# Kernel tuning notes

Hardware: AMD Instinct MI355X
Metric: run time of the kernel (lower is better)

Reference implementation:

```python
"""Hybrid streaming-encoder trunk: parallel chunked band attention and an S5 diagonal state-space mixer, merged by sigmoid gates.

Inputs:
  x: (BATCH, SEQ, D_MODEL) float32 residual stream
  per-layer parameters stacked on a leading DEPTH axis
Output:
  (BATCH, SEQ, D_MODEL) float32, final-RMSNorm'd residual stream

Per layer:
  h = RMSNorm(x)
  [q,k,v,z_a | u,z_s | g_a,g_s] = h @ W_in            (one combined input projection)
  y_a = BandAttn(q,k,v) * silu(z_a) @ W_attn_out      (chunk + 8 previous chunks, rel-pos bias)
  y_s = GLU(gelu(S5(u))) * silu(z_s) @ W_ssm_out      (ZOH complex-diagonal SSM, associative scan)
  x = x + (sigmoid(g_a) * y_a + sigmoid(g_s) * y_s) @ W_out
Finally out = RMSNorm(x).
"""
import math
import jax, jax.numpy as jnp
from jax import lax
import numpy as np

D_MODEL = 1024
BATCH = 8
SEQ = 4096
DEPTH = 1

CHUNK = 64
LEFT_CHUNKS = 8
BAND_CHUNKS = LEFT_CHUNKS + 1
BAND = BAND_CHUNKS * CHUNK

N_HEADS = 8
HEAD_DIM = 64
ATTN_WIDTH = N_HEADS * HEAD_DIM
MAX_REL = 128
N_REL = CHUNK + MAX_REL
ATTN_SCALE = 1.0 / math.sqrt(HEAD_DIM)
NEG_INF = -1e30

SSM_WIDTH = 512
SSM_GROUP = 16
SSM_GROUPS = SSM_WIDTH // SSM_GROUP
SSM_STATE = 64
DT_MIN = 0.001
DT_MAX = 0.1

NORM_EPS = 1e-6
IN_COLS = 4 * ATTN_WIDTH + 2 * SSM_WIDTH + 2 * D_MODEL
SPLITS = list(np.cumsum([ATTN_WIDTH, ATTN_WIDTH, ATTN_WIDTH, ATTN_WIDTH, SSM_WIDTH, SSM_WIDTH, D_MODEL])[:])


def rms_norm(x, gain):
    xf = x.astype(jnp.float32)
    inv = lax.rsqrt(jnp.mean(xf * xf, axis=-1, keepdims=True) + NORM_EPS)
    return (xf * inv * gain.astype(jnp.float32)).astype(x.dtype)


def band_attention(q, k, v, rel_bias):
    """q,k,v: (B, L, H, Dh); rel_bias: (H, N_REL). Each chunk attends to itself and the 8 previous chunks."""
    b, l, h, dh = q.shape
    nc = l // CHUNK
    qc = q.reshape(b, nc, CHUNK, h, dh)
    kc = k.reshape(b, nc, CHUNK, h, dh)
    vc = v.reshape(b, nc, CHUNK, h, dh)
    pad = ((0, 0), (LEFT_CHUNKS, 0), (0, 0), (0, 0), (0, 0))
    kp = jnp.pad(kc, pad)
    vp = jnp.pad(vc, pad)
    k_band = jnp.stack([kp[:, j:j + nc] for j in range(BAND_CHUNKS)], axis=2).reshape(b, nc, BAND, h, dh)
    v_band = jnp.stack([vp[:, j:j + nc] for j in range(BAND_CHUNKS)], axis=2).reshape(b, nc, BAND, h, dh)
    scores = jnp.einsum("bnqhd,bnkhd->bnhqk", qc, k_band,
                        preferred_element_type=jnp.float32) * ATTN_SCALE
    qi = jnp.arange(CHUNK)[:, None] + LEFT_CHUNKS * CHUNK
    kp_idx = jnp.arange(BAND)[None, :]
    rel = jnp.clip(qi - kp_idx, -(CHUNK - 1), MAX_REL) + (CHUNK - 1)
    bias = rel_bias.astype(jnp.float32)[:, rel]
    key_chunk = jnp.arange(nc)[:, None] - LEFT_CHUNKS + (jnp.arange(BAND) // CHUNK)[None, :]
    valid = (key_chunk >= 0)[None, :, None, None, :]
    scores = jnp.where(valid, scores + bias[None, None], NEG_INF)
    probs = jax.nn.softmax(scores, axis=-1).astype(v.dtype)
    out = jnp.einsum("bnhqk,bnkhd->bnqhd", probs, v_band)
    return out.reshape(b, l, h * dh)


def _complex_linear_combine(e1, e2):
    a1r, a1i, b1r, b1i = e1
    a2r, a2i, b2r, b2i = e2
    ar = a2r * a1r - a2i * a1i
    ai = a2r * a1i + a2i * a1r
    br = a2r * b1r - a2i * b1i + b2r
    bi = a2r * b1i + a2i * b1r + b2i
    return ar, ai, br, bi


def s5_ssm(u, a_re, a_im, log_dt, b_re, b_im, c_re, c_im, d_skip):
    """u: (B, L, SSM_WIDTH). Groups of SSM_GROUP channels drive one SSM_STATE-dim complex diagonal state."""
    bsz, l, _ = u.shape
    f32 = jnp.float32
    uf = u.astype(f32).reshape(bsz, l, SSM_GROUPS, SSM_GROUP)
    lam_re = a_re.astype(f32)
    lam_im = a_im.astype(f32)
    dt = jnp.exp(log_dt.astype(f32))[:, None]
    mag = jnp.exp(lam_re * dt)
    ab_re = mag * jnp.cos(lam_im * dt)
    ab_im = mag * jnp.sin(lam_im * dt)
    n_re = ab_re - 1.0
    n_im = ab_im
    den = lam_re * lam_re + lam_im * lam_im
    f_re = ((n_re * lam_re + n_im * lam_im) / den)[..., None]
    f_im = ((n_im * lam_re - n_re * lam_im) / den)[..., None]
    br_ = b_re.astype(f32)
    bi_ = b_im.astype(f32)
    bb_re = f_re * br_ - f_im * bi_
    bb_im = f_re * bi_ + f_im * br_
    bu_re = jnp.einsum("blgc,gpc->blgp", uf, bb_re)
    bu_im = jnp.einsum("blgc,gpc->blgp", uf, bb_im)
    a_r = jnp.broadcast_to(ab_re, bu_re.shape)
    a_i = jnp.broadcast_to(ab_im, bu_im.shape)
    _, _, h_re, h_im = lax.associative_scan(_complex_linear_combine, (a_r, a_i, bu_re, bu_im), axis=1)
    y = (jnp.einsum("blgp,gcp->blgc", h_re, c_re.astype(f32))
         - jnp.einsum("blgp,gcp->blgc", h_im, c_im.astype(f32)))
    y = y.reshape(bsz, l, SSM_WIDTH) + d_skip.astype(f32) * uf.reshape(bsz, l, SSM_WIDTH)
    return y.astype(u.dtype)


def setup_inputs(seed: int = 0) -> dict:
    key = jax.random.key(seed)
    ks = jax.random.split(key, 20)
    f32 = jnp.float32
    x = jax.random.normal(ks[0], (BATCH, SEQ, D_MODEL), f32)
    norm_gain = 1.0 + 0.02 * jax.random.normal(ks[1], (DEPTH, D_MODEL), f32)
    w_in = jax.random.normal(ks[2], (DEPTH, D_MODEL, IN_COLS), f32) * D_MODEL ** -0.5
    rel_bias = 0.1 * jax.random.normal(ks[3], (DEPTH, N_HEADS, N_REL), f32)
    n_idx = jnp.arange(SSM_STATE, dtype=f32)[None, None, :]
    ssm_a_re = -0.5 + 0.01 * jax.random.normal(ks[4], (DEPTH, SSM_GROUPS, SSM_STATE), f32)
    ssm_a_im = math.pi * n_idx + 0.01 * jax.random.normal(ks[5], (DEPTH, SSM_GROUPS, SSM_STATE), f32)
    ssm_log_dt = jax.random.uniform(ks[6], (DEPTH, SSM_GROUPS), f32,
                                    minval=math.log(DT_MIN), maxval=math.log(DT_MAX))
    b_scale = (2.0 * SSM_GROUP) ** -0.5
    ssm_b_re = jax.random.normal(ks[7], (DEPTH, SSM_GROUPS, SSM_STATE, SSM_GROUP), f32) * b_scale
    ssm_b_im = jax.random.normal(ks[8], (DEPTH, SSM_GROUPS, SSM_STATE, SSM_GROUP), f32) * b_scale
    c_scale = (2.0 * SSM_STATE) ** -0.5
    ssm_c_re = jax.random.normal(ks[9], (DEPTH, SSM_GROUPS, SSM_GROUP, SSM_STATE), f32) * c_scale
    ssm_c_im = jax.random.normal(ks[10], (DEPTH, SSM_GROUPS, SSM_GROUP, SSM_STATE), f32) * c_scale
    ssm_d = jax.random.normal(ks[11], (DEPTH, SSM_WIDTH), f32)
    w_glu = jax.random.normal(ks[12], (DEPTH, SSM_WIDTH, 2 * SSM_WIDTH), f32) * SSM_WIDTH ** -0.5
    b_glu = 0.01 * jax.random.normal(ks[13], (DEPTH, 2 * SSM_WIDTH), f32)
    w_attn_out = jax.random.normal(ks[14], (DEPTH, ATTN_WIDTH, D_MODEL), f32) * ATTN_WIDTH ** -0.5
    w_ssm_out = jax.random.normal(ks[15], (DEPTH, SSM_WIDTH, D_MODEL), f32) * SSM_WIDTH ** -0.5
    gate_bias = 0.01 * jax.random.normal(ks[16], (DEPTH, 2 * D_MODEL), f32)
    w_out = jax.random.normal(ks[17], (DEPTH, D_MODEL, D_MODEL), f32) * D_MODEL ** -0.5
    final_gain = 1.0 + 0.02 * jax.random.normal(ks[18], (D_MODEL,), f32)
    return {"x": x, "norm_gain": norm_gain, "w_in": w_in, "rel_bias": rel_bias,
            "ssm_a_re": ssm_a_re, "ssm_a_im": ssm_a_im, "ssm_log_dt": ssm_log_dt,
            "ssm_b_re": ssm_b_re, "ssm_b_im": ssm_b_im, "ssm_c_re": ssm_c_re, "ssm_c_im": ssm_c_im,
            "ssm_d": ssm_d, "w_glu": w_glu, "b_glu": b_glu, "w_attn_out": w_attn_out,
            "w_ssm_out": w_ssm_out, "gate_bias": gate_bias, "w_out": w_out, "final_gain": final_gain}


def reference(x, norm_gain, w_in, rel_bias, ssm_a_re, ssm_a_im, ssm_log_dt, ssm_b_re, ssm_b_im,
              ssm_c_re, ssm_c_im, ssm_d, w_glu, b_glu, w_attn_out, w_ssm_out, gate_bias, w_out,
              final_gain):
    bsz, l, _ = x.shape
    for layer in range(DEPTH):
        h = rms_norm(x, norm_gain[layer])
        proj = h @ w_in[layer]
        q, k, v, z_a, u, z_s, g_a, g_s = jnp.split(proj, SPLITS, axis=-1)
        g_a = g_a + gate_bias[layer, :D_MODEL]
        g_s = g_s + gate_bias[layer, D_MODEL:]
        heads = lambda t: t.reshape(bsz, l, N_HEADS, HEAD_DIM)
        y_a = band_attention(heads(q), heads(k), heads(v), rel_bias[layer])
        y_a = (y_a * jax.nn.silu(z_a)) @ w_attn_out[layer]
        y_s = s5_ssm(u, ssm_a_re[layer], ssm_a_im[layer], ssm_log_dt[layer], ssm_b_re[layer],
                     ssm_b_im[layer], ssm_c_re[layer], ssm_c_im[layer], ssm_d[layer])
        y_s = jax.nn.gelu(y_s)
        glu_a, glu_b = jnp.split(y_s @ w_glu[layer] + b_glu[layer], 2, axis=-1)
        y_s = glu_a * jax.nn.sigmoid(glu_b)
        y_s = (y_s * jax.nn.silu(z_s)) @ w_ssm_out[layer]
        merged = jax.nn.sigmoid(g_a) * y_a + jax.nn.sigmoid(g_s) * y_s
        x = x + merged @ w_out[layer]
    return rms_norm(x, final_gain)
```

## Files before the change

kernel.hip:

```cpp
#include <hip/hip_runtime.h>
#include <hip/hip_cooperative_groups.h>
#include <cstdio>
#include <cstdint>
namespace cg = cooperative_groups;

#define LAS __attribute__((address_space(3)))
typedef unsigned short bf16_t;
typedef short bf16x8 __attribute__((ext_vector_type(8)));
typedef short s16x4 __attribute__((ext_vector_type(4)));
typedef float f32x2 __attribute__((ext_vector_type(2)));
typedef float f32x4 __attribute__((ext_vector_type(4)));
typedef float f32x16 __attribute__((ext_vector_type(16)));
typedef unsigned u32x2 __attribute__((ext_vector_type(2)));
typedef unsigned u32x4 __attribute__((ext_vector_type(4)));
typedef __bf16 bf16x2_t __attribute__((ext_vector_type(2)));

constexpr int M_TOK = 32768, DM = 1024, NIN = 5120, SEQ = 4096, NBATCH = 8;
constexpr int C_Q = 0, C_K = 512, C_V = 1024, C_ZA = 1536, C_U = 2048, C_ZS = 2560, C_GA = 3072, C_GS = 4096;
constexpr float NORM_EPS = 1e-6f;
constexpr float LOG2E = 1.4426950408889634f;
constexpr size_t MiB = 1u << 20;
constexpr size_t WS_WIN = 0, WS_WGLU = 10 * MiB, WS_WAO = 11 * MiB, WS_WSO = 12 * MiB, WS_WOUT = 13 * MiB, WS_SSQ = 15 * MiB;
constexpr size_t WS_XN = 32 * MiB;
constexpr size_t WS_PROJ = 96 * MiB;
constexpr size_t WS_END = 416 * MiB;
constexpr int LDS_BYTES = 147456;
constexpr int NWAVES = 8;

__device__ __forceinline__ unsigned cvtpk(float lo, float hi) { f32x2 v = {lo, hi}; bf16x2_t b = __builtin_convertvector(v, bf16x2_t); return __builtin_bit_cast(unsigned, b); }
__device__ __forceinline__ float bflo(unsigned w) { return __uint_as_float(w << 16); }
__device__ __forceinline__ float bfhi(unsigned w) { return __uint_as_float(w & 0xffff0000u); }
__device__ __forceinline__ float sigm(float x) { return __builtin_amdgcn_rcpf(1.f + __builtin_amdgcn_exp2f(-LOG2E * x)); }
__device__ __forceinline__ float silu_f(float x) { return x * sigm(x); }
__device__ __forceinline__ float gelu_tanh_f(float x) { return x * sigm(1.5957691216057308f * (x + 0.044715f * x * x * x)); }
__device__ __forceinline__ float wave_sum(float v) {
#pragma unroll
    for (int o = 1; o < 64; o <<= 1) v += __shfl_xor(v, o);
    return v;
}

namespace pg8 {
constexpr int BM = 256, BK = 64, HALF = 128, HTB = HALF * BK * 2, STAGE_BYTES = 8 * HTB, NXCD = 8, WGM = 8;
__host__ __device__ __forceinline__ int lds_byte(int r, int c) { const int st = (r >> 4) * 2 + (c >> 5), rr = r & 15, cc = c & 31, ob = rr * 64 + cc * 2; return st * 1024 + (ob ^ (((ob >> 9) & 1) << 5)); }
__host__ __device__ __forceinline__ void stage_rc(int b, int& R, int& C) { const int st = b / 1024, sb = b % 1024, swz = sb ^ (((sb >> 9) & 1) << 5); R = (st >> 1) * 16 + swz / 64; C = (st & 1) * 32 + (swz % 64) / 2; }
__host__ __device__ __forceinline__ int perm32(int rho) { const int n = rho >> 4, i = rho & 15; return 8 * (i >> 2) + 4 * n + (i & 3); }

struct Unit { int pm, pn, z; };
struct Gemm { const bf16_t* A0; const bf16_t* A1; const bf16_t* B0; const bf16_t* B1; int lda, K; };

struct StaticOrder {
    int nM, nN, nwg, G, c, nz;
    __device__ void init(int M, int N, int G_, int c_, int nz_) { nM = M / BM; nN = N / BM; nwg = nM * nN; G = G_; c = c_; nz = nz_; }
    __device__ bool next(int i, Unit& u) const {
        const int ti = (nz == 2) ? (i >> 1) : i; u.z = (nz == 2) ? (i & 1) : 0;
        const long L = (long)ti * G + c; if (L >= nwg) return false;
        int wgid = (int)L; { const int q = nwg / NXCD, r = nwg % NXCD, xcd = wgid % NXCD, off = wgid / NXCD; wgid = (xcd < r ? xcd * (q + 1) : r * (q + 1) + (xcd - r) * q) + off; }
        const int nig = WGM * nN, gid = wgid / nig, fm = gid * WGM, gsz = (nM - fm) < WGM ? (nM - fm) : WGM;
        u.pm = fm + ((wgid % nig) % gsz); u.pn = (wgid % nig) / gsz; return true;
    }
};

template <class Epi>
__device__ __forceinline__ void gemm_phase(LAS unsigned char* lds, const Gemm g, const StaticOrder& S, const Epi& E) {
    int tid = threadIdx.x; asm volatile("" : "+v"(tid));
    const int wid = __builtin_amdgcn_readfirstlane(tid >> 6), lane = tid & 63, wr = wid >> 2, wc = wid & 3, fr = lane & 15, fq = lane >> 4;
    const int K = g.K, nt = K / BK, lda = g.lda;
    unsigned voffA[2], voffB[2];
#pragma unroll
    for (int i = 0; i < 2; ++i) { int R, C; stage_rc(tid * 16 + i * 8192, R, C); const int Rb = (R & ~31) + perm32(R & 31);
        voffA[i] = (unsigned)(R * lda + C) * 2u; voffB[i] = (unsigned)(Rb * K + C) * 2u; }
    const size_t kstep = (size_t)(BK * 2);
    const size_t hstepA = (size_t)HALF * lda * 2, tstepA = 2 * hstepA;
    const size_t hstepB = (size_t)HALF * K * 2, tstepB = 2 * hstepB;
    const unsigned ldsw = (unsigned)wid * 1024u;
    const int aoff = lds_byte(wr * 64 + fr, fq * 8), boff = lds_byte(wc * 32 + fr, fq * 8);
#define PG8_SA(b, h) (((b) * 2 + (h)) * HTB)
#define PG8_SB(b, h) ((4 + (b) * 2 + (h)) * HTB)
#define PG8_STAGE(bufoff, gbase, voff) do { _Pragma("unroll") for (int _i = 0; _i < 2; ++_i) \
        __builtin_amdgcn_global_load_lds((const unsigned*)((const char*)(gbase) + (voff)[_i]), (LAS unsigned*)(lds + (bufoff) + ldsw + _i * 8192), 16, 0, 0); } while (0)
#define PG8_LDA(dst, b, h) do { _Pragma("unroll") for (int m = 0; m < 4; ++m) _Pragma("unroll") for (int k = 0; k < 2; ++k) dst[m][k] = *(const LAS bf16x8*)(lds + PG8_SA(b, h) + aoff + m * 2048 + k * 1024); } while (0)
#define PG8_LDB(dst, b, h) do { _Pragma("unroll") for (int n = 0; n < 2; ++n) _Pragma("unroll") for (int k = 0; k < 2; ++k) dst[n][k] = *(const LAS bf16x8*)(lds + PG8_SB(b, h) + boff + n * 2048 + k * 1024); } while (0)
#define PG8_MMA(ai, bj, At, Bt) do { __builtin_amdgcn_s_setprio(1); _Pragma("unroll") for (int m = 0; m < 4; ++m) _Pragma("unroll") for (int n = 0; n < 2; ++n) _Pragma("unroll") for (int k = 0; k < 2; ++k) \
        acc[ai][bj][m][n] = __builtin_amdgcn_mfma_f32_16x16x32_bf16(Bt[n][k], At[m][k], acc[ai][bj][m][n], 0, 0, 0); __builtin_amdgcn_s_setprio(0); } while (0)
#define PG8_WAIT_V(n) asm volatile("s_waitcnt vmcnt(" #n ")" ::: "memory")
#define PG8_WAIT_L(n) asm volatile("s_waitcnt lgkmcnt(" #n ")" ::: "memory")
#define PG8_BAR __builtin_amdgcn_s_barrier()
#define PG8_SCHED __builtin_amdgcn_sched_barrier(0)
    Unit cur, nxt; int ui = 0;
    if (!S.next(0, cur)) return;
    f32x4 acc[2][2][4][2];
#pragma unroll
    for (int a = 0; a < 2; ++a)
#pragma unroll
        for (int b = 0; b < 2; ++b)
#pragma unroll
            for (int m = 0; m < 4; ++m)
#pragma unroll
                for (int n = 0; n < 2; ++n) acc[a][b][m][n] = (f32x4){0.f, 0.f, 0.f, 0.f};
    bf16x8 At[4][2], B0[2][2], B1[2][2];
    const char* cA = (const char*)(cur.z ? g.A1 : g.A0) + (size_t)cur.pm * tstepA; const char* cB = (const char*)(cur.z ? g.B1 : g.B0) + (size_t)cur.pn * tstepB;
    PG8_STAGE(PG8_SB(0, 0), cB, voffB); PG8_STAGE(PG8_SB(0, 1), cB + hstepB, voffB); PG8_STAGE(PG8_SA(0, 0), cA, voffA); PG8_STAGE(PG8_SA(0, 1), cA + hstepA, voffA);
    if (wr == 1) PG8_BAR;
    PG8_WAIT_V(2); PG8_BAR;
    PG8_STAGE(PG8_SB(1, 0), cB + kstep, voffB); PG8_STAGE(PG8_SA(1, 0), cA + kstep, voffA); PG8_STAGE(PG8_SB(1, 1), cB + hstepB + kstep, voffB);
    PG8_WAIT_V(6); PG8_BAR;
    for (;;) {
        const bool has_next = S.next(ui + 1, nxt);
        const char* nA = has_next ? (const char*)(nxt.z ? g.A1 : g.A0) + (size_t)nxt.pm * tstepA : cA; const char* nB = has_next ? (const char*)(nxt.z ? g.B1 : g.B0) + (size_t)nxt.pn * tstepB : cB;
        for (int t = 0; t < nt; t += 2) {
            const bool last = (t == nt - 2);
// ... 150 lines not shown
    s = (q == 0) ? sp : (q == 1) ? cp : (q == 2) ? -sp : -cp;
    c = (q == 0) ? cp : (q == 1) ? -sp : (q == 2) ? -cp : sp;
}
struct SsmIn { const float *a_re, *a_im, *log_dt, *b_re, *b_im, *c_re, *c_im, *d; };
constexpr int SSM_HROW = 272;
constexpr int SSM_HTILE = 32 * SSM_HROW;
constexpr int SSM_E_OFF = NWAVES * SSM_HTILE;

__device__ __forceinline__ void ssm_unit(int b, int g, bf16_t* PROJ, const SsmIn& si, LAS unsigned char* lds, int wave, int lane) {
    asm volatile("" : "+v"(lane));
    const int n = lane & 31, hi = lane >> 5;
    const float dt = expf(si.log_dt[g]);
    float ar[2], ai[2], fre[2], fim[2];
#pragma unroll
    for (int s = 0; s < 2; ++s) { const int p = 32 * s + n;
        const float lre = si.a_re[g * 64 + p], lim = si.a_im[g * 64 + p];
        const float xx = lre * dt, th = lim * dt;
        const float em1 = xx * (1.f + xx * 0.5f * (1.f + xx * (1.f / 3.f) * (1.f + xx * 0.25f * (1.f + xx * 0.2f * (1.f + xx * (1.f / 6.f) * (1.f + xx * (1.f / 7.f)))))));
        const float mag = 1.f + em1;
        float sn, cs, sh, ch; sincos_acc(th, sn, cs); sincos_acc(0.5f * th, sh, ch);
        const float cm1 = -2.f * sh * sh;
        ar[s] = mag * cs; ai[s] = mag * sn;
        const float nre = em1 * cs + cm1, nim = mag * sn, den = lre * lre + lim * lim;
        fre[s] = (nre * lre + nim * lim) / den; fim[s] = (nim * lre - nre * lim) / den; }
    bf16x8 Bf[4];
#pragma unroll
    for (int s = 0; s < 2; ++s) { const int p = 32 * s + n; const float* br = si.b_re + ((size_t)(g * 64 + p)) * 16 + 8 * hi; const float* bi = si.b_im + ((size_t)(g * 64 + p)) * 16 + 8 * hi;
        float vr[8], vi[8];
#pragma unroll
        for (int j = 0; j < 8; ++j) { const float r_ = br[j], i_ = bi[j]; vr[j] = fre[s] * r_ - fim[s] * i_; vi[j] = fre[s] * i_ + fim[s] * r_; }
        u32x4 wr_, wi_; wr_.x = cvtpk(vr[0], vr[1]); wr_.y = cvtpk(vr[2], vr[3]); wr_.z = cvtpk(vr[4], vr[5]); wr_.w = cvtpk(vr[6], vr[7]);
        wi_.x = cvtpk(vi[0], vi[1]); wi_.y = cvtpk(vi[2], vi[3]); wi_.z = cvtpk(vi[4], vi[5]); wi_.w = cvtpk(vi[6], vi[7]);
        Bf[2 * s] = __builtin_bit_cast(bf16x8, wr_); Bf[2 * s + 1] = __builtin_bit_cast(bf16x8, wi_); }
    bf16x8 Cf[4];
    { const int c = lane & 15, q4 = lane >> 4;
#pragma unroll
        for (int ks = 0; ks < 4; ++ks) { float v[8];
#pragma unroll
            for (int j = 0; j < 8; ++j) { const int np = 8 * ks + 2 * q4 + (j >> 2), cb = j & 3; const int p = np + 32 * (cb >> 1);
                v[j] = (cb & 1) ? -si.c_im[((size_t)(g * 16 + c)) * 64 + p] : si.c_re[((size_t)(g * 16 + c)) * 64 + p]; }
            u32x4 w; w.x = cvtpk(v[0], v[1]); w.y = cvtpk(v[2], v[3]); w.z = cvtpk(v[4], v[5]); w.w = cvtpk(v[6], v[7]);
            Cf[ks] = __builtin_bit_cast(bf16x8, w); } }
    const int rho = n, ho = (rho >> 2) & 1, rr = (rho & 3) + 4 * (rho >> 3);
    bf16_t* ubase = PROJ + ((size_t)b * SEQ + 256 * (2 * wave + ho) + rr) * NIN + C_U + 16 * g + 8 * hi;
    LAS float* E = (LAS float*)(lds + SSM_E_OFF);
    const f32x16 z16 = {0.f, 0.f, 0.f, 0.f, 0.f, 0.f, 0.f, 0.f, 0.f, 0.f, 0.f, 0.f, 0.f, 0.f, 0.f, 0.f};
    float hre[2] = {0.f, 0.f}, him[2] = {0.f, 0.f};
    {
        bf16x8 uf = *(const bf16x8*)ubase;
        for (int blk = 0; blk < 16; ++blk) {
            bf16x8 ufn = uf; if (blk < 15) ufn = *(const bf16x8*)(ubase + (size_t)(16 * (blk + 1)) * NIN);
            f32x16 a4[4];
#pragma unroll
            for (int cb = 0; cb < 4; ++cb) a4[cb] = __builtin_amdgcn_mfma_f32_32x32x16_bf16(uf, Bf[cb], z16, 0, 0, 0);
#pragma unroll
            for (int r = 0; r < 16; ++r) {
#pragma unroll
                for (int s = 0; s < 2; ++s) { const float tr = fmaf(-ai[s], him[s], a4[2 * s][r]), ti = fmaf(ai[s], hre[s], a4[2 * s + 1][r]);
                    hre[s] = fmaf(ar[s], hre[s], tr); him[s] = fmaf(ar[s], him[s], ti); } }
            uf = ufn;
        }
        const int ss = 2 * wave + hi;
        E[ss * 128 + 0 * 32 + n] = hre[0]; E[ss * 128 + 1 * 32 + n] = him[0]; E[ss * 128 + 2 * 32 + n] = hre[1]; E[ss * 128 + 3 * 32 + n] = him[1];
    }
    __syncthreads();
    {
        float pr[2], pi[2];
#pragma unroll
        for (int s = 0; s < 2; ++s) { pr[s] = ar[s]; pi[s] = ai[s];
#pragma unroll
            for (int i = 0; i < 8; ++i) { const float t = pr[s] * pr[s] - pi[s] * pi[s]; pi[s] = 2.f * pr[s] * pi[s]; pr[s] = t; } }
        const int ss = 2 * wave + hi;
        hre[0] = hre[1] = him[0] = him[1] = 0.f;
        for (int k = 0; k < 15; ++k) { if (k < ss) {
#pragma unroll
                for (int s = 0; s < 2; ++s) { const float er = E[k * 128 + (2 * s) * 32 + n], ei = E[k * 128 + (2 * s + 1) * 32 + n];
                    const float t = pr[s] * hre[s] - pi[s] * him[s] + er; him[s] = pr[s] * him[s] + pi[s] * hre[s] + ei; hre[s] = t; } } }
    }
    {
        LAS unsigned char* Ht = lds + wave * SSM_HTILE;
        const int tk = lane & 15, q4 = lane >> 4;
        f32x4 dsk = *(const f32x4*)(si.d + 16 * g + 4 * q4);
        bf16x8 uf = *(const bf16x8*)ubase;
        for (int blk = 0; blk < 16; ++blk) {
            bf16x8 ufn = uf; if (blk < 15) ufn = *(const bf16x8*)(ubase + (size_t)(16 * (blk + 1)) * NIN);
            f32x16 a4[4];
#pragma unroll
            for (int cb = 0; cb < 4; ++cb) a4[cb] = __builtin_amdgcn_mfma_f32_32x32x16_bf16(uf, Bf[cb], z16, 0, 0, 0);
#pragma unroll
            for (int r = 0; r < 16; ++r) {
#pragma unroll
                for (int s = 0; s < 2; ++s) { const float tr = fmaf(-ai[s], him[s], a4[2 * s][r]), ti = fmaf(ai[s], hre[s], a4[2 * s + 1][r]);
                    hre[s] = fmaf(ar[s], hre[s], tr); him[s] = fmaf(ar[s], him[s], ti); }
                u32x2 w; w.x = cvtpk(hre[0], him[0]); w.y = cvtpk(hre[1], him[1]);
                *(LAS u32x2*)(Ht + (16 * hi + r) * SSM_HROW + 8 * n) = w; }
            asm volatile("s_waitcnt lgkmcnt(0)" ::: "memory");
#pragma unroll
            for (int tb = 0; tb < 2; ++tb) {
                f32x4 y = {0.f, 0.f, 0.f, 0.f};
#pragma unroll
                for (int ks = 0; ks < 4; ++ks) { const bf16x8 hb = *(const LAS bf16x8*)(Ht + (16 * tb + tk) * SSM_HROW + (32 * ks + 8 * q4) * 2);
                    y = __builtin_amdgcn_mfma_f32_16x16x32_bf16(Cf[ks], hb, y, 0, 0, 0); }
                bf16_t* up = PROJ + ((size_t)b * SEQ + 256 * (2 * wave + tb) + 16 * blk + tk) * NIN + C_U + 16 * g + 4 * q4;
                const u32x2 uu = *(const u32x2*)up;
                const float y0 = gelu_tanh_f(y[0] + dsk[0] * bflo(uu.x)), y1 = gelu_tanh_f(y[1] + dsk[1] * bfhi(uu.x));
                const float y2 = gelu_tanh_f(y[2] + dsk[2] * bflo(uu.y)), y3 = gelu_tanh_f(y[3] + dsk[3] * bfhi(uu.y));
                u32x2 w; w.x = cvtpk(y0, y1); w.y = cvtpk(y2, y3);
                *(u32x2*)up = w;
            }
            asm volatile("s_waitcnt lgkmcnt(0)" ::: "memory");
            uf = ufn;
        }
    }
    __syncthreads();
}

constexpr int ATT_WAVE_LDS = 2 * 4096 + 1024;
__device__ __forceinline__ void attn_build_table(const float* rel_bias, int h, LAS unsigned char* wl, int lane) {
    LAS float* T = (LAS float*)(wl + 8192);
    const float c0 = rel_bias[h * 192 + 191];
#pragma unroll
    for (int i = 0; i < 4; ++i) { const int idx = lane + 64 * i; T[idx] = (idx < 191) ? (rel_bias[h * 192 + idx] - c0) * LOG2E : 0.f; }
    asm volatile("s_waitcnt lgkmcnt(0)" ::: "memory");
}
__device__ __forceinline__ void attn_unit(int b, int nchunk, int h, bf16_t* PROJ, LAS unsigned char* wl, int lane) {
    asm volatile("" : "+v"(lane));
    const int q32 = lane & 31, hi = lane >> 5;
    const LAS float* T = (const LAS float*)(wl + 8192);
    const size_t tok0 = (size_t)b * SEQ + (size_t)nchunk * 64;
    bf16x8 qf[2][4];
#pragma unroll
    for (int qb = 0; qb < 2; ++qb)
#pragma unroll
        for (int ds = 0; ds < 4; ++ds) qf[qb][ds] = *(const bf16x8*)(PROJ + (tok0 + 32 * qb + q32) * NIN + C_Q + h * 64 + 16 * ds + 8 * hi);
    f32x16 o[2][2];
#pragma unroll
    for (int db = 0; db < 2; ++db)
#pragma unroll
        for (int qb = 0; qb < 2; ++qb)
#pragma unroll
            for (int r = 0; r < 16; ++r) o[db][qb][r] = 0.f;
    float mrun[2] = {-1e30f, -1e30f}, lrun[2] = {0.f, 0.f};
    const int j0 = (nchunk < 8) ? (8 - nchunk) : 0;
    const int t0 = 2 * j0;
#define KTOK(t) ((size_t)b * SEQ + (size_t)(nchunk - 8 + ((t) >> 1)) * 64 + 32 * ((t) & 1))
    bf16x8 kf[4]; u32x4 vch[4];
    { const size_t kt = KTOK(t0);
#pragma unroll
        for (int ds = 0; ds < 4; ++ds) kf[ds] = *(const bf16x8*)(PROJ + (kt + q32) * NIN + C_K + h * 64 + 16 * ds + 8 * hi);
#pragma unroll
        for (int i = 0; i < 4; ++i) { const int cc = lane + 64 * i, key = cc >> 3, c8 = cc & 7; vch[i] = *(const u32x4*)(PROJ + (kt + key) * NIN + C_V + h * 64 + 8 * c8); }
#pragma unroll
        for (int i = 0; i < 4; ++i) { const int cc = lane + 64 * i, key = cc >> 3, c8 = cc & 7; *(LAS u32x4*)(wl + (t0 & 1) * 4096 + (c8 >> 2) * 2048 + key * 64 + (c8 & 3) * 16) = vch[i]; }
    }
    const int gI = lane >> 4, li = lane & 15, qrow = li >> 2, pp = li & 3;
    const int vtr_off = (4 * hi + qrow) * 64 + (16 * (gI & 1) + 4 * pp) * 2;
    for (int t = t0; t < 18; ++t) {
        bf16x8 kfn[4];
        const bool more = (t + 1 < 18);
        if (more) { const size_t kt = KTOK(t + 1);
#pragma unroll
            for (int ds = 0; ds < 4; ++ds) kfn[ds] = *(const bf16x8*)(PROJ + (kt + q32) * NIN + C_K + h * 64 + 16 * ds + 8 * hi);
#pragma unroll
            for (int i = 0; i < 4; ++i) { const int cc = lane + 64 * i, key = cc >> 3, c8 = cc & 7; vch[i] = *(const u32x4*)(PROJ + (kt + key) * NIN + C_V + h * 64 + 8 * c8); }
        } else {
#pragma unroll
            for (int ds = 0; ds < 4; ++ds) kfn[ds] = kf[ds];
        }
        const int j = t >> 1, kb = t & 1;
        f32x16 s[2];
        if (j >= 6) {
#pragma unroll
            for (int qb = 0; qb < 2; ++qb) { const int base = 32 * qb + q32 - 32 * kb - 4 * hi + 64 * (8 - j) + 63;
#pragma unroll
                for (int r = 0; r < 16; ++r) s[qb][r] = T[base - ((r & 3) + 8 * (r >> 2))]; }
        } else {
#pragma unroll
            for (int qb = 0; qb < 2; ++qb)
#pragma unroll
                for (int r = 0; r < 16; ++r) s[qb][r] = 0.f;
        }
#pragma unroll
        for (int ds = 0; ds < 4; ++ds)
#pragma unroll
            for (int qb = 0; qb < 2; ++qb) s[qb] = __builtin_amdgcn_mfma_f32_32x32x16_bf16(kf[ds], qf[qb][ds], s[qb], 0, 0, 0);
        bf16x8 pf[2][2];
#pragma unroll
        for (int qb = 0; qb < 2; ++qb) {
            float mx = s[qb][0];
#pragma unroll
            for (int r = 1; r < 16; ++r) mx = fmaxf(mx, s[qb][r]);
            mx = fmaxf(mx, __shfl_xor(mx, 32));
            const float mnew = fmaxf(mrun[qb], mx);
            const float alpha = __builtin_amdgcn_exp2f(mrun[qb] - mnew);
            mrun[qb] = mnew;
            float ls = 0.f;
#pragma unroll
            for (int r = 0; r < 16; ++r) { const float p = __builtin_amdgcn_exp2f(s[qb][r] - mnew); s[qb][r] = p; ls += p; }
            lrun[qb] = lrun[qb] * alpha + ls;
#pragma unroll
            for (int db = 0; db < 2; ++db)
#pragma unroll
                for (int r = 0; r < 16; ++r) o[db][qb][r] *= alpha;
#pragma unroll
            for (int s2 = 0; s2 < 2; ++s2) { u32x4 w; w.x = cvtpk(s[qb][8 * s2 + 0], s[qb][8 * s2 + 1]); w.y = cvtpk(s[qb][8 * s2 + 2], s[qb][8 * s2 + 3]);
                w.z = cvtpk(s[qb][8 * s2 + 4], s[qb][8 * s2 + 5]); w.w = cvtpk(s[qb][8 * s2 + 6], s[qb][8 * s2 + 7]); pf[qb][s2] = __builtin_bit_cast(bf16x8, w); }
        }
        asm volatile("s_waitcnt lgkmcnt(0)" ::: "memory");
        { LAS unsigned char* vb = wl + (t & 1) * 4096 + vtr_off;
#pragma unroll
            for (int db = 0; db < 2; ++db)
#pragma unroll
                for (int s2 = 0; s2 < 2; ++s2) {
                    const s16x4 lo = __builtin_bit_cast(s16x4, __builtin_amdgcn_ds_read_tr16_b64_v4i16((LAS s16x4*)(vb + db * 2048 + (16 * s2) * 64)));
                    const s16x4 hh = __builtin_bit_cast(s16x4, __builtin_amdgcn_ds_read_tr16_b64_v4i16((LAS s16x4*)(vb + db * 2048 + (16 * s2 + 8) * 64)));
                    const bf16x8 vf = {lo[0], lo[1], lo[2], lo[3], hh[0], hh[1], hh[2], hh[3]};
#pragma unroll
                    for (int qb = 0; qb < 2; ++qb) o[db][qb] = __builtin_amdgcn_mfma_f32_32x32x16_bf16(vf, pf[qb][s2], o[db][qb], 0, 0, 0);
                } }
        asm volatile("s_waitcnt lgkmcnt(0)" ::: "memory");
        if (more) {
#pragma unroll
            for (int i = 0; i < 4; ++i) { const int cc = lane + 64 * i, key = cc >> 3, c8 = cc & 7; *(LAS u32x4*)(wl + ((t + 1) & 1) * 4096 + (c8 >> 2) * 2048 + key * 64 + (c8 & 3) * 16) = vch[i]; }
        }
#pragma unroll
        for (int ds = 0; ds < 4; ++ds) kf[ds] = kfn[ds];
    }
#undef KTOK
#pragma unroll
    for (int qb = 0; qb < 2; ++qb) {
        const float lt = lrun[qb] + __shfl_xor(lrun[qb], 32);
        const float inv = 1.0f / lt;
        bf16_t* rowp = PROJ + (tok0 + 32 * qb + q32) * NIN + h * 64;
#pragma unroll
        for (int db = 0; db < 2; ++db)
#pragma unroll
            for (int g4 = 0; g4 < 4; ++g4) { const int d0 = 32 * db + 8 * g4 + 4 * hi;
                const u32x2 za = *(const u32x2*)(rowp + C_ZA + d0);
                u32x2 w; w.x = cvtpk(o[db][qb][4 * g4 + 0] * inv * bflo(za.x), o[db][qb][4 * g4 + 1] * inv * bfhi(za.x));
                w.y = cvtpk(o[db][qb][4 * g4 + 2] * inv * bflo(za.y), o[db][qb][4 * g4 + 3] * inv * bfhi(za.y));
                *(u32x2*)(rowp + C_Q + d0) = w; }
    }
    asm volatile("s_waitcnt lgkmcnt(0)" ::: "memory");
}

struct Args {
    const float* in[19]; float* out; unsigned char* ws;
};

__global__ void __launch_bounds__(NWAVES * 64, 2) fwd_megakernel(Args a) {
    extern __shared__ __attribute__((aligned(16))) unsigned char lds_raw[];
    LAS unsigned char* lds = (LAS unsigned char*)lds_raw;
    cg::grid_group grid = cg::this_grid();
    const int tid = threadIdx.x, lane = tid & 63, wave = __builtin_amdgcn_readfirstlane(tid >> 6);
    const int G = gridDim.x, bx = blockIdx.x;
    const int vcu = (G % 8 == 0) ? (bx % 8) * (G / 8) + bx / 8 : bx;
    unsigned char* ws = a.ws;
    const float* x = a.in[0];
    bf16_t* WinT = (bf16_t*)(ws + WS_WIN); bf16_t* WgluT = (bf16_t*)(ws + WS_WGLU); bf16_t* WaoT = (bf16_t*)(ws + WS_WAO);
    bf16_t* WsoT = (bf16_t*)(ws + WS_WSO); bf16_t* WoutT = (bf16_t*)(ws + WS_WOUT);
    float* SSQ = (float*)(ws + WS_SSQ);
    bf16_t* XN = (bf16_t*)(ws + WS_XN);
    bf16_t* PROJ = (bf16_t*)(ws + WS_PROJ);

    {
        LAS float* scr = (LAS float*)(lds + wave * 16384);
        const int gw = bx * NWAVES + wave, NGW = G * NWAVES;
        constexpr int I_IN = (DM / 64) * (NIN / 32), I_GLU = (512 / 64) * (1024 / 32), I_AO = I_GLU, I_SO = I_GLU, I_OUT = (DM / 64) * (DM / 32);
        constexpr int NITEMS = I_IN + I_GLU + I_AO + I_SO + I_OUT;
        for (int it = gw; it < NITEMS; it += NGW) {
            int r = it;
            if (r < I_IN) { p0_transpose_item(a.in[2], DM, NIN, WinT, false, scr, r, lane); continue; } r -= I_IN;
            if (r < I_GLU) { p0_transpose_item(a.in[12], 512, 1024, WgluT, true, scr, r, lane); continue; } r -= I_GLU;
            if (r < I_AO) { p0_transpose_item(a.in[14], 512, 1024, WaoT, false, scr, r, lane); continue; } r -= I_AO;
            if (r < I_SO) { p0_transpose_item(a.in[15], 512, 1024, WsoT, false, scr, r, lane); continue; } r -= I_SO;
            p0_transpose_item(a.in[17], DM, DM, WoutT, false, scr, r, lane);
        }
        const float* gain = a.in[1];
        f32x4 gv[4];
#pragma unroll
        for (int j = 0; j < 4; ++j) gv[j] = *(const f32x4*)(gain + 4 * lane + 256 * j);
        for (int m = gw; m < M_TOK; m += NGW) {
            const f32x4* xr = (const f32x4*)(x + (size_t)m * DM) + lane;
            f32x4 v[4]; float s = 0.f;
#pragma unroll
            for (int j = 0; j < 4; ++j) { v[j] = xr[64 * j]; s += (v[j][0] * v[j][0] + v[j][1] * v[j][1]) + (v[j][2] * v[j][2] + v[j][3] * v[j][3]); }
            const float inv = 1.0f / sqrtf(wave_sum(s) * (1.f / DM) + NORM_EPS);
            u32x2* o8 = (u32x2*)(XN + (size_t)m * DM) + lane;
#pragma unroll
            for (int j = 0; j < 4; ++j) { u32x2 w; w.x = cvtpk(v[j][0] * inv * gv[j][0], v[j][1] * inv * gv[j][1]); w.y = cvtpk(v[j][2] * inv * gv[j][2], v[j][3] * inv * gv[j][3]); o8[64 * j] = w; }
        }
    }
    grid.sync();

    {
        pg8::Gemm g{XN, XN, WinT, WinT, DM, DM}; pg8::StaticOrder S; S.init(M_TOK, NIN, G, bx, 1);
        pg8::EpiProj E{PROJ, a.in[16]};
        pg8::gemm_phase<pg8::EpiProj>(lds, g, S, E);
    }
    grid.sync();

    {
        SsmIn si{a.in[4], a.in[5], a.in[6], a.in[7], a.in[8], a.in[9], a.in[10], a.in[11]};
        for (int sidx = vcu; sidx < NBATCH * 32; sidx += G) ssm_unit(sidx >> 5, sidx & 31, PROJ, si, lds, wave, lane);
        LAS unsigned char* wl = lds + wave * ATT_WAVE_LDS;
        attn_build_table(a.in[3], wave, wl, lane);
        const int NU = NBATCH * 64, per = (NU + G - 1) / G;
        for (int i = 0; i < per; ++i) { const int uidx = vcu * per + i; if (uidx < NU) attn_unit(uidx >> 6, uidx & 63, wave, PROJ, wl, lane); }
    }
    grid.sync();

    {
        pg8::Gemm g{PROJ + C_U, PROJ + C_U, WgluT, WgluT, NIN, 512}; pg8::StaticOrder S; S.init(M_TOK, 1024, G, bx, 1);
        pg8::EpiGlu E{PROJ, a.in[13]};
        pg8::gemm_phase<pg8::EpiGlu>(lds, g, S, E);
    }
    grid.sync();

    {
        pg8::Gemm g{PROJ + C_Q, PROJ + C_ZS, WaoT, WsoT, NIN, 512}; pg8::StaticOrder S; S.init(M_TOK, DM, G, bx, 2);
        pg8::EpiMerge E{PROJ, a.out, XN};
        pg8::gemm_phase<pg8::EpiMerge>(lds, g, S, E);
    }
    grid.sync();

    {
        pg8::Gemm g{XN, XN, WoutT, WoutT, DM, DM}; pg8::StaticOrder S; S.init(M_TOK, DM, G, bx, 1);
        pg8::EpiOut E{x, a.out, SSQ};
        pg8::gemm_phase<pg8::EpiOut>(lds, g, S, E);
    }
    grid.sync();

    {
        const int gw = bx * NWAVES + wave, NGW = G * NWAVES;
        const float* gain = a.in[18];
        f32x4 gv[4];
#pragma unroll
        for (int j = 0; j < 4; ++j) gv[j] = *(const f32x4*)(gain + 4 * lane + 256 * j);
        for (int m = gw; m < M_TOK; m += NGW) {
            const f32x4* sp = (const f32x4*)(SSQ + (size_t)m * 16);
            const f32x4 s0 = sp[0], s1 = sp[1], s2 = sp[2], s3 = sp[3];
            const float ss = ((s0[0] + s0[1]) + (s0[2] + s0[3])) + ((s1[0] + s1[1]) + (s1[2] + s1[3])) + ((s2[0] + s2[1]) + (s2[2] + s2[3])) + ((s3[0] + s3[1]) + (s3[2] + s3[3]));
            const float inv = 1.0f / sqrtf(ss * (1.f / DM) + NORM_EPS);
            f32x4* orow = (f32x4*)(a.out + (size_t)m * DM) + lane;
#pragma unroll
            for (int j = 0; j < 4; ++j) { f32x4 v = orow[64 * j]; v = v * inv * gv[j]; orow[64 * j] = v; }
        }
    }
}

extern "C" void kernel_launch(void* const* d_in, const int* in_sizes, int n_in, void* d_out, int out_size, void* d_ws, size_t ws_size, hipStream_t stream) {
    static int grid = 0;
    if (grid == 0) {
        if (n_in != 19 || in_sizes[0] != M_TOK * DM || out_size != M_TOK * DM || ws_size < WS_END) { fprintf(stderr, "kernel_launch: unexpected shapes (n_in %d, ws %zu)\n", n_in, ws_size); grid = -1; return; }
        int dev = 0, cus = 0, per_cu = 0;
        hipGetDevice(&dev);
        hipDeviceGetAttribute(&cus, hipDeviceAttributeMultiprocessorCount, dev);
        hipFuncSetAttribute((const void*)fwd_megakernel, hipFuncAttributeMaxDynamicSharedMemorySize, LDS_BYTES);
        hipOccupancyMaxActiveBlocksPerMultiprocessor(&per_cu, (const void*)fwd_megakernel, NWAVES * 64, LDS_BYTES);
        if (per_cu < 1) per_cu = 1;
        grid = cus * per_cu;
        (void)hipGetLastError();
    }
    if (grid < 0) return;
    Args a{};
    for (int i = 0; i < 19; ++i) a.in[i] = (const float*)d_in[i];
    a.out = (float*)d_out; a.ws = (unsigned char*)d_ws;
    void* args[] = {&a};
    hipError_t e = hipLaunchCooperativeKernel((const void*)fwd_megakernel, dim3(grid), dim3(NWAVES * 64), args, LDS_BYTES, stream);
    if (e != hipSuccess) fprintf(stderr, "cooperative launch failed: %s (grid %d)\n", hipGetErrorString(e), grid);
}
```

Before: 1.042 ms.

## Replace cooperative grid.sync with hierarchical per-XCD atomic barrier, prefetch SSM skip inputs

Replaces each cooperative-groups grid.sync between megakernel phases with a custom two-level barrier. Blocks first arrive on a per-XCD counter, then one leader per XCD arrives on a top-level counter, with a spin timeout as a safety valve. The goal is to cut the cost of grid-wide synchronisation across chiplets. The control words are zeroed by an extra memset before each launch. The change also software-pipelines the SSM skip-term u loads one block ahead and processes two rows per wave in the RMSNorm loops to expose more memory parallelism, at the cost of extra registers.

```diff
diff --git a/kernel.hip b/kernel.hip
--- a/kernel.hip
+++ b/kernel.hip
@@ -21,11 +21,13 @@
 constexpr float LOG2E = 1.4426950408889634f;
 constexpr size_t MiB = 1u << 20;
 constexpr size_t WS_WIN = 0, WS_WGLU = 10 * MiB, WS_WAO = 11 * MiB, WS_WSO = 12 * MiB, WS_WOUT = 13 * MiB, WS_SSQ = 15 * MiB;
+constexpr size_t WS_CTL = 17 * MiB, CTL_ZERO_BYTES = 16384;
 constexpr size_t WS_XN = 32 * MiB;
 constexpr size_t WS_PROJ = 96 * MiB;
 constexpr size_t WS_END = 416 * MiB;
 constexpr int LDS_BYTES = 147456;
 constexpr int NWAVES = 8;
+constexpr int MISC_OFF = 131072 + 64;
 
 __device__ __forceinline__ unsigned cvtpk(float lo, float hi) { f32x2 v = {lo, hi}; bf16x2_t b = __builtin_convertvector(v, bf16x2_t); return __builtin_bit_cast(unsigned, b); }
 __device__ __forceinline__ float bflo(unsigned w) { return __uint_as_float(w << 16); }
@@ -342,8 +344,12 @@
         const int tk = lane & 15, q4 = lane >> 4;
         f32x4 dsk = *(const f32x4*)(si.d + 16 * g + 4 * q4);
         bf16x8 uf = *(const bf16x8*)ubase;
+        bf16_t* up0 = PROJ + ((size_t)b * SEQ + 256 * (2 * wave) + tk) * NIN + C_U + 16 * g + 4 * q4;
+        u32x2 uuc[2] = {*(const u32x2*)up0, *(const u32x2*)(up0 + (size_t)256 * NIN)};
         for (int blk = 0; blk < 16; ++blk) {
-            bf16x8 ufn = uf; if (blk < 15) ufn = *(const bf16x8*)(ubase + (size_t)(16 * (blk + 1)) * NIN);
+            bf16x8 ufn = uf; u32x2 uun[2] = {uuc[0], uuc[1]};
+            if (blk < 15) { ufn = *(const bf16x8*)(ubase + (size_t)(16 * (blk + 1)) * NIN);
+                uun[0] = *(const u32x2*)(up0 + (size_t)(16 * (blk + 1)) * NIN); uun[1] = *(const u32x2*)(up0 + (size_t)(256 + 16 * (blk + 1)) * NIN); }
             f32x16 a4[4];
 #pragma unroll
             for (int cb = 0; cb < 4; ++cb) a4[cb] = __builtin_amdgcn_mfma_f32_32x32x16_bf16(uf, Bf[cb], z16, 0, 0, 0);
@@ -361,15 +367,15 @@
 #pragma unroll
                 for (int ks = 0; ks < 4; ++ks) { const bf16x8 hb = *(const LAS bf16x8*)(Ht + (16 * tb + tk) * SSM_HROW + (32 * ks + 8 * q4) * 2);
                     y = __builtin_amdgcn_mfma_f32_16x16x32_bf16(Cf[ks], hb, y, 0, 0, 0); }
-                bf16_t* up = PROJ + ((size_t)b * SEQ + 256 * (2 * wave + tb) + 16 * blk + tk) * NIN + C_U + 16 * g + 4 * q4;
-                const u32x2 uu = *(const u32x2*)up;
+                bf16_t* up = up0 + (size_t)(256 * tb + 16 * blk) * NIN;
+                const u32x2 uu = uuc[tb];
                 const float y0 = gelu_tanh_f(y[0] + dsk[0] * bflo(uu.x)), y1 = gelu_tanh_f(y[1] + dsk[1] * bfhi(uu.x));
                 const float y2 = gelu_tanh_f(y[2] + dsk[2] * bflo(uu.y)), y3 = gelu_tanh_f(y[3] + dsk[3] * bfhi(uu.y));
                 u32x2 w; w.x = cvtpk(y0, y1); w.y = cvtpk(y2, y3);
                 *(u32x2*)up = w;
             }
             asm volatile("s_waitcnt lgkmcnt(0)" ::: "memory");
-            uf = ufn;
+            uf = ufn; uuc[0] = uun[0]; uuc[1] = uun[1];
         }
     }
     __syncthreads();
@@ -504,8 +510,69 @@
     asm volatile("s_waitcnt lgkmcnt(0)" ::: "memory");
 }
 
+#define XB_TMO      128
+#define XB_XCNT(j)  (256  + 64 * (j))
+#define XB_XSUB(j)  (1280 + 64 * (j))
+#define XB_XGEN(j)  (2304 + 64 * (j))
+#define XB_TOP      3328
+#define XB_TOPGEN   3392
+#define XCD_BAR_WORDS 3456
+#define XB_SPIN_CAP (1u << 20)
+__device__ __forceinline__ unsigned xb_ld(unsigned* p)              { return __hip_atomic_load(p, __ATOMIC_RELAXED, __HIP_MEMORY_SCOPE_AGENT); }
+__device__ __forceinline__ unsigned xb_add(unsigned* p, unsigned v) { return __hip_atomic_fetch_add(p, v, __ATOMIC_RELAXED, __HIP_MEMORY_SCOPE_AGENT); }
+__device__ __forceinline__ unsigned xb_xcc_id() { return (unsigned)__builtin_amdgcn_s_getreg((3 << 11) | 20) & 0xFu; }
+#define XB_SPIN(cond, bar) do { unsigned _sp = 0; while (cond) { __builtin_amdgcn_s_sleep(1); \
+    if ((++_sp & 255u) == 0u) { if (xb_ld(&(bar)[XB_TMO])) break; if (_sp > XB_SPIN_CAP) { atomicAdd(&(bar)[XB_TMO], 1u); break; } } } } while (0)
+struct XcdBarrier { unsigned* bar; unsigned x; volatile LAS unsigned* st; };
+__device__ __forceinline__ XcdBarrier xcd_barrier_post(unsigned* bar, volatile LAS unsigned* st) {
+    XcdBarrier b; b.bar = bar; b.x = xb_xcc_id(); b.st = st;
+    if (threadIdx.x == 0) (void)xb_add(&bar[XB_XCNT(b.x)], 1u);
+    return b;
+}
+__device__ __forceinline__ void xcd_barrier_complete(unsigned* bar, unsigned x, unsigned& nloc, unsigned& nx) {
+    const unsigned G = gridDim.x * gridDim.y * gridDim.z;
+    unsigned sum, cnt, mine, sp = 0u;
+    for (;;) {
+        sum = 0u; cnt = 0u; mine = 0u;
+#pragma unroll
+        for (unsigned j = 0; j < 16; ++j) { const unsigned c = xb_ld(&bar[XB_XCNT(j)]); sum += c; cnt += (c > 0u) ? 1u : 0u; mine = (j == x) ? c : mine; }
+        if (sum == G) break;
+        __builtin_amdgcn_s_sleep(1);
+        if ((++sp & 255u) == 0u) { if (xb_ld(&bar[XB_TMO])) break; if (sp > XB_SPIN_CAP) { atomicAdd(&bar[XB_TMO], 1u); break; } }
+    }
+    nloc = mine > 0u ? mine : 1u; nx = cnt > 0u ? cnt : 1u;
+}
+__device__ __forceinline__ void xcd_barrier(const XcdBarrier& b) {
+    asm volatile("s_waitcnt vmcnt(0)" ::: "memory");
+    __syncthreads();
+    if (threadIdx.x == 0) {
+        unsigned* bar = b.bar;
+        __builtin_amdgcn_s_waitcnt(0);
+        unsigned nloc = b.st[0], nx = b.st[1];
+        if (nloc == 0u) { xcd_barrier_complete(bar, b.x, nloc, nx); b.st[0] = nloc; b.st[1] = nx; }
+        const unsigned old = xb_add(&bar[XB_XSUB(b.x)], 1u);
+        const unsigned gen = old / nloc;
+        if (old + 1u == (gen + 1u) * nloc) {
+            __builtin_amdgcn_fence(__ATOMIC_RELEASE, "agent");
+            asm volatile("s_waitcnt vmcnt(0)" ::: "memory");
+            const unsigned og = xb_add(&bar[XB_TOP], 1u);
+            const unsigned tg = og / nx;
+            if (og + 1u == (tg + 1u) * nx) xb_add(&bar[XB_TOPGEN], 1u);
+            else XB_SPIN(xb_ld(&bar[XB_TOPGEN]) == tg, bar);
+            __builtin_amdgcn_fence(__ATOMIC_ACQUIRE, "agent");
+            xb_add(&bar[XB_XGEN(b.x)], 1u);
+            asm volatile("s_waitcnt vmcnt(0)" ::: "memory");
+        } else {
+            XB_SPIN(xb_ld(&bar[XB_XGEN(b.x)]) == gen, bar);
+            __builtin_amdgcn_fence(__ATOMIC_ACQUIRE, "agent");
+            asm volatile("s_waitcnt vmcnt(0)" ::: "memory");
+        }
+    }
+    __syncthreads();
+}
+
 struct Args {
-    const float* in[19]; float* out; unsigned char* ws;
+    const float* in[19]; float* out; unsigned char* ws; int use_cg; int pad;
 };
 
 __global__ void __launch_bounds__(NWAVES * 64, 2) fwd_megakernel(Args a) {
@@ -514,6 +581,10 @@
     cg::grid_group grid = cg::this_grid();
     const int tid = threadIdx.x, lane = tid & 63, wave = __builtin_amdgcn_readfirstlane(tid >> 6);
     const int G = gridDim.x, bx = blockIdx.x;
+    if (tid < 2) ((volatile LAS unsigned*)(lds + MISC_OFF))[tid] = 0u;
+    __syncthreads();
+    const XcdBarrier xbar = xcd_barrier_post((unsigned*)(a.ws + WS_CTL), (volatile LAS unsigned*)(lds + MISC_OFF));
+#define GRID_SEAM() do { if (a.use_cg) grid.sync(); else xcd_barrier(xbar); } while (0)
     const int vcu = (G % 8 == 0) ? (bx % 8) * (G / 8) + bx / 8 : bx;
     unsigned char* ws = a.ws;
     const float* x = a.in[0];
@@ -540,25 +611,31 @@
         f32x4 gv[4];
 #pragma unroll
         for (int j = 0; j < 4; ++j) gv[j] = *(const f32x4*)(gain + 4 * lane + 256 * j);
-        for (int m = gw; m < M_TOK; m += NGW) {
-            const f32x4* xr = (const f32x4*)(x + (size_t)m * DM) + lane;
-            f32x4 v[4]; float s = 0.f;
-#pragma unroll
-            for (int j = 0; j < 4; ++j) { v[j] = xr[64 * j]; s += (v[j][0] * v[j][0] + v[j][1] * v[j][1]) + (v[j][2] * v[j][2] + v[j][3] * v[j][3]); }
-            const float inv = 1.0f / sqrtf(wave_sum(s) * (1.f / DM) + NORM_EPS);
+        for (int m = gw; m < M_TOK; m += 2 * NGW) {
+            const int m1 = m + NGW; const bool two = m1 < M_TOK;
+            const f32x4* xr0 = (const f32x4*)(x + (size_t)m * DM) + lane; const f32x4* xr1 = (const f32x4*)(x + (size_t)(two ? m1 : m) * DM) + lane;
+            f32x4 v[4], w4[4]; float s = 0.f, s1 = 0.f;
+#pragma unroll
+            for (int j = 0; j < 4; ++j) { v[j] = xr0[64 * j]; w4[j] = xr1[64 * j]; }
+#pragma unroll
+            for (int j = 0; j < 4; ++j) { s += (v[j][0] * v[j][0] + v[j][1] * v[j][1]) + (v[j][2] * v[j][2] + v[j][3] * v[j][3]); s1 += (w4[j][0] * w4[j][0] + w4[j][1] * w4[j][1]) + (w4[j][2] * w4[j][2] + w4[j][3] * w4[j][3]); }
+            const float inv = 1.0f / sqrtf(wave_sum(s) * (1.f / DM) + NORM_EPS), inv1 = 1.0f / sqrtf(wave_sum(s1) * (1.f / DM) + NORM_EPS);
             u32x2* o8 = (u32x2*)(XN + (size_t)m * DM) + lane;
 #pragma unroll
             for (int j = 0; j < 4; ++j) { u32x2 w; w.x = cvtpk(v[j][0] * inv * gv[j][0], v[j][1] * inv * gv[j][1]); w.y = cvtpk(v[j][2] * inv * gv[j][2], v[j][3] * inv * gv[j][3]); o8[64 * j] = w; }
-        }
-    }
-    grid.sync();
+            if (two) { u32x2* o9 = (u32x2*)(XN + (size_t)m1 * DM) + lane;
+#pragma unroll
+                for (int j = 0; j < 4; ++j) { u32x2 w; w.x = cvtpk(w4[j][0] * inv1 * gv[j][0], w4[j][1] * inv1 * gv[j][1]); w.y = cvtpk(w4[j][2] * inv1 * gv[j][2], w4[j][3] * inv1 * gv[j][3]); o9[64 * j] = w; } }
+        }
+    }
+    GRID_SEAM();
 
     {
         pg8::Gemm g{XN, XN, WinT, WinT, DM, DM}; pg8::StaticOrder S; S.init(M_TOK, NIN, G, bx, 1);
         pg8::EpiProj E{PROJ, a.in[16]};
         pg8::gemm_phase<pg8::EpiProj>(lds, g, S, E);
     }
-    grid.sync();
+    GRID_SEAM();
 
     {
         SsmIn si{a.in[4], a.in[5], a.in[6], a.in[7], a.in[8], a.in[9], a.in[10], a.in[11]};
@@ -568,28 +645,28 @@
         const int NU = NBATCH * 64, per = (NU + G - 1) / G;
         for (int i = 0; i < per; ++i) { const int uidx = vcu * per + i; if (uidx < NU) attn_unit(uidx >> 6, uidx & 63, wave, PROJ, wl, lane); }
     }
-    grid.sync();
+    GRID_SEAM();
 
     {
         pg8::Gemm g{PROJ + C_U, PROJ + C_U, WgluT, WgluT, NIN, 512}; pg8::StaticOrder S; S.init(M_TOK, 1024, G, bx, 1);
         pg8::EpiGlu E{PROJ, a.in[13]};
         pg8::gemm_phase<pg8::EpiGlu>(lds, g, S, E);
     }
-    grid.sync();
+    GRID_SEAM();
 
     {
         pg8::Gemm g{PROJ + C_Q, PROJ + C_ZS, WaoT, WsoT, NIN, 512}; pg8::StaticOrder S; S.init(M_TOK, DM, G, bx, 2);
         pg8::EpiMerge E{PROJ, a.out, XN};
         pg8::gemm_phase<pg8::EpiMerge>(lds, g, S, E);
     }
-    grid.sync();
+    GRID_SEAM();
 
     {
         pg8::Gemm g{XN, XN, WoutT, WoutT, DM, DM}; pg8::StaticOrder S; S.init(M_TOK, DM, G, bx, 1);
         pg8::EpiOut E{x, a.out, SSQ};
         pg8::gemm_phase<pg8::EpiOut>(lds, g, S, E);
     }
-    grid.sync();
+    GRID_SEAM();
 
     {
         const int gw = bx * NWAVES + wave, NGW = G * NWAVES;
@@ -597,14 +674,22 @@
         f32x4 gv[4];
 #pragma unroll
         for (int j = 0; j < 4; ++j) gv[j] = *(const f32x4*)(gain + 4 * lane + 256 * j);
-        for (int m = gw; m < M_TOK; m += NGW) {
-            const f32x4* sp = (const f32x4*)(SSQ + (size_t)m * 16);
-            const f32x4 s0 = sp[0], s1 = sp[1], s2 = sp[2], s3 = sp[3];
+        for (int m = gw; m < M_TOK; m += 2 * NGW) {
+            const int m1 = m + NGW; const bool two = m1 < M_TOK; const int mb = two ? m1 : m;
+            const f32x4* sp = (const f32x4*)(SSQ + (size_t)m * 16); const f32x4* sq = (const f32x4*)(SSQ + (size_t)mb * 16);
+            const f32x4 s0 = sp[0], s1 = sp[1], s2 = sp[2], s3 = sp[3], t0 = sq[0], t1 = sq[1], t2 = sq[2], t3 = sq[3];
+            f32x4* orow = (f32x4*)(a.out + (size_t)m * DM) + lane; f32x4* orow1 = (f32x4*)(a.out + (size_t)mb * DM) + lane;
+            f32x4 v[4], w4[4];
+#pragma unroll
+            for (int j = 0; j < 4; ++j) { v[j] = orow[64 * j]; w4[j] = orow1[64 * j]; }
             const float ss = ((s0[0] + s0[1]) + (s0[2] + s0[3])) + ((s1[0] + s1[1]) + (s1[2] + s1[3])) + ((s2[0] + s2[1]) + (s2[2] + s2[3])) + ((s3[0] + s3[1]) + (s3[2] + s3[3]));
-            const float inv = 1.0f / sqrtf(ss * (1.f / DM) + NORM_EPS);
-            f32x4* orow = (f32x4*)(a.out + (size_t)m * DM) + lane;
-#pragma unroll
-            for (int j = 0; j < 4; ++j) { f32x4 v = orow[64 * j]; v = v * inv * gv[j]; orow[64 * j] = v; }
+            const float st = ((t0[0] + t0[1]) + (t0[2] + t0[3])) + ((t1[0] + t1[1]) + (t1[2] + t1[3])) + ((t2[0] + t2[1]) + (t2[2] + t2[3])) + ((t3[0] + t3[1]) + (t3[2] + t3[3]));
+            const float inv = 1.0f / sqrtf(ss * (1.f / DM) + NORM_EPS), inv1 = 1.0f / sqrtf(st * (1.f / DM) + NORM_EPS);
+#pragma unroll
+            for (int j = 0; j < 4; ++j) orow[64 * j] = v[j] * inv * gv[j];
+            if (two) {
+#pragma unroll
+                for (int j = 0; j < 4; ++j) orow1[64 * j] = w4[j] * inv1 * gv[j]; }
         }
     }
 }
@@ -625,7 +710,8 @@
     if (grid < 0) return;
     Args a{};
     for (int i = 0; i < 19; ++i) a.in[i] = (const float*)d_in[i];
-    a.out = (float*)d_out; a.ws = (unsigned char*)d_ws;
+    a.out = (float*)d_out; a.ws = (unsigned char*)d_ws; a.use_cg = 0; a.pad = 0;
+    if (hipMemsetAsync((char*)d_ws + WS_CTL, 0, CTL_ZERO_BYTES, stream) != hipSuccess) { fprintf(stderr, "kernel_launch: memset failed\n"); return; }
     void* args[] = {&a};
     hipError_t e = hipLaunchCooperativeKernel((const void*)fwd_megakernel, dim3(grid), dim3(NWAVES * 64), args, LDS_BYTES, stream);
     if (e != hipSuccess) fprintf(stderr, "cooperative launch failed: %s (grid %d)\n", hipGetErrorString(e), grid);
```

After: 886.2 us. 1.18x faster.
